# Kernel tuning notes

Hardware: AMD Instinct MI355X
Metric: run time of the kernel (lower is better)

Reference implementation:

```python
import jax, jax.numpy as jnp
from jax import lax
import numpy as np

D_MODEL = 1024
BATCH = 16
SEQ = 256
DEPTH = 2
DEC_BATCH = 4
DEC_SEQ = 2048
PAST_LEN = 512

GRID_W = 64
HEAD_DIM = 64
H_A = 8
KVH_A = 2
H_B = 4
H_C = 4
WINDOW = 128
BLOCK = 128
NA_ROWS = 8
NA_COLS = 16
ROPE_BASE = 10000.0
N_EXPERTS = 16
CAPACITY_FACTOR = 2
D_FF = 1024
LN_EPS = 1e-6


F32 = jnp.float32


def _split_sizes():
    qa, kva = H_A * HEAD_DIM, KVH_A * HEAD_DIM
    b, c = H_B * HEAD_DIM, H_C * HEAD_DIM
    return [qa, kva, kva, b, b, b, c, c, c, c]


def _layernorm(x, g, b):
    xf = x.astype(F32)
    mu = xf.mean(-1, keepdims=True)
    var = jnp.square(xf - mu).mean(-1, keepdims=True)
    return ((xf - mu) * lax.rsqrt(var + LN_EPS) * g.astype(F32) + b.astype(F32)).astype(x.dtype)


def _modulation(cond, w, b):
    m = jax.nn.silu(cond) @ w + b
    return [p[:, None, :] for p in jnp.split(m, 6, axis=-1)]


def _project(h, w_in):
    bsz, L = h.shape[:2]
    pts = np.cumsum(_split_sizes())[:-1].tolist()
    qa, ka, va, qb, kb, vb, qc, kc, vc, gc = jnp.split(h @ w_in, pts, axis=-1)
    hd = lambda t, n: t.reshape(bsz, L, n, HEAD_DIM)
    return (hd(qa, H_A), hd(ka, KVH_A), hd(va, KVH_A), hd(qb, H_B), hd(kb, H_B), hd(vb, H_B),
            hd(qc, H_C), hd(kc, H_C), hd(vc, H_C), gc)


def _axial_rope(x):
    L = x.shape[1]
    t = np.arange(L)
    row, col = t // GRID_W, t % GRID_W
    half = HEAD_DIM // 2
    inv = 1.0 / (ROPE_BASE ** (np.arange(0, half, 2) / half))

    def rot(xp, pos):
        ang = jnp.asarray(pos[:, None] * inv[None, :], F32)
        cos, sin = jnp.cos(ang)[None, :, None, :], jnp.sin(ang)[None, :, None, :]
        x1, x2 = jnp.split(xp.astype(F32), 2, axis=-1)
        return jnp.concatenate([x1 * cos - x2 * sin, x1 * sin + x2 * cos], -1)

    xr, xc = jnp.split(x, 2, axis=-1)
    return jnp.concatenate([rot(xr, row), rot(xc, col)], -1).astype(x.dtype)


def _to_blocks(x):
    bsz, L = x.shape[:2]
    return jnp.moveaxis(x.reshape(bsz, L // BLOCK, BLOCK, *x.shape[2:]), 1, 0)


def _from_blocks(x):
    x = jnp.moveaxis(x, 0, 1)
    return x.reshape(x.shape[0], -1, *x.shape[3:])


def _gqa_attn(q, k, v, mask=None, sink=None):
    bsz, Q, H, d = q.shape
    kvh = k.shape[2]
    g = H // kvh
    qg = q.reshape(bsz, Q, kvh, g, d)
    s = jnp.einsum('bqhgd,bkhd->bhgqk', qg, k).astype(F32) * (d ** -0.5)
    if mask is not None:
        s = jnp.where(mask, s, -jnp.inf)
    m = s.max(-1, keepdims=True)
    if sink is not None:
        sk = sink.astype(F32).reshape(kvh, g, 1, 1)
        m = jnp.maximum(m, sk)
    p = jnp.exp(s - m)
    den = p.sum(-1, keepdims=True)
    if sink is not None:
        den = den + jnp.exp(sk - m)
    o = jnp.einsum('bhgqk,bkhd->bqhgd', (p / den).astype(v.dtype), v)
    return o.reshape(bsz, Q, H, d)


def _ctx_attn(q, k, v, sink=None):
    out = lax.map(lambda qb: _gqa_attn(qb, k, v, None, sink), _to_blocks(q))
    return _from_blocks(out)


def _window_attn_latent(q, k, v, kc, vc, sink):
    bsz, L = q.shape[:2]
    nb = L // BLOCK
    Lc = kc.shape[1]

    def windows(t):
        tb = jnp.pad(t, [(0, 0), (BLOCK, BLOCK), (0, 0), (0, 0)]).reshape(bsz, nb + 2, BLOCK, *t.shape[2:])
        return jnp.moveaxis(jnp.concatenate([tb[:, :-2], tb[:, 1:-1], tb[:, 2:]], axis=2), 1, 0)

    qi = np.arange(nb)[:, None, None] * BLOCK + np.arange(BLOCK)[None, :, None]
    kj = np.arange(nb)[:, None, None] * BLOCK - BLOCK + np.arange(3 * BLOCK)[None, None, :]
    band = (np.abs(qi - kj) <= WINDOW) & (kj >= 0) & (kj < L)
    full = jnp.asarray(np.concatenate([band, np.ones((nb, BLOCK, Lc), bool)], -1))

    def blk(args):
        qb, kb, vb, mb = args
        return _gqa_attn(qb, jnp.concatenate([kb, kc], 1), jnp.concatenate([vb, vc], 1), mb, sink)

    out = lax.map(blk, (_to_blocks(q), windows(k), windows(v), full))
    return _from_blocks(out)


def _na_indices(L):
    rows = L // GRID_W
    kh, kw = min(NA_ROWS, rows), min(NA_COLS, GRID_W)
    t = np.arange(L)
    r, c = t // GRID_W, t % GRID_W
    rs = np.clip(r - kh // 2, 0, rows - kh)
    cs = np.clip(c - kw // 2, 0, GRID_W - kw)
    kr = rs[:, None, None] + np.arange(kh)[None, :, None]
    kc = cs[:, None, None] + np.arange(kw)[None, None, :]
    kr, kc = np.broadcast_arrays(kr, kc)
    idx = (kr * GRID_W + kc).reshape(L, kh * kw)
    dr = (kr - r[:, None, None]).reshape(L, -1) + NA_ROWS - 1
    dc = (kc - c[:, None, None]).reshape(L, -1) + NA_COLS - 1
    return idx, dr, dc


def _na_latent(q, k, v, kc, vc, rpb):
    bsz, L, H, d = q.shape
    nb = L // BLOCK
    idx, dr, dc = _na_indices(L)
    K = idx.shape[1]
    bias = jnp.moveaxis(rpb[:, dr, dc].reshape(H, nb, BLOCK, K), 1, 0)
    scale = d ** -0.5

    def blk(args):
        qb, ib, bb = args
        kn, vn = k[:, ib], v[:, ib]
        s_nb = jnp.einsum('bqhd,bqkhd->bhqk', qb, kn).astype(F32) * scale + bb.astype(F32)
        s_cx = jnp.einsum('bqhd,bkhd->bhqk', qb, kc).astype(F32) * scale
        p = jax.nn.softmax(jnp.concatenate([s_nb, s_cx], -1), axis=-1).astype(v.dtype)
        return (jnp.einsum('bhqk,bqkhd->bqhd', p[..., :K], vn)
                + jnp.einsum('bhqk,bkhd->bqhd', p[..., K:], vc))

    out = lax.map(blk, (_to_blocks(q), jnp.asarray(idx.reshape(nb, BLOCK, K), jnp.int32), bias))
    return _from_blocks(out)


def _retention_dir(q, k, v, log_gamma, s0):
    j = np.arange(BLOCK).astype(np.float32)
    rel = j[:, None] - j[None, :]
    lg = log_gamma.astype(F32)
    dmat = jnp.where(jnp.asarray(rel >= 0), jnp.exp(lg[:, None, None] * np.maximum(rel, 0.0)), 0.0)
    xi = jnp.exp(lg[None, :] * (j[:, None] + 1.0))
    zeta = jnp.exp(lg[None, :] * (BLOCK - 1.0 - j)[:, None])
    g_chunk = jnp.exp(lg * BLOCK)

    def step(S, args):
        qc, kc, vc = args
        inner = jnp.einsum('bhij,bjhe->bihe', jnp.einsum('bihd,bjhd->bhij', qc, kc) * dmat, vc)
        cross = jnp.einsum('bihd,bhde->bihe', qc, S) * xi[None, :, :, None]
        S = S * g_chunk[None, :, None, None] + jnp.einsum('bjhd,bjhe->bhde', kc * zeta[None, :, :, None], vc)
        return S, inner + cross

    S, out = lax.scan(step, s0.astype(F32), (_to_blocks(q), _to_blocks(k), _to_blocks(v)))
    return _from_blocks(out), S


def _retention(q, k, v, lg, s0_f, s0_b):
    qf, kf, vf = q.astype(F32), k.astype(F32) * (HEAD_DIM ** -0.5), v.astype(F32)
    of, sf = _retention_dir(qf, kf, vf, lg[0], s0_f)
    ob, sb = _retention_dir(qf[:, ::-1], kf[:, ::-1], vf[:, ::-1], lg[1], s0_b)
    return of + ob[:, ::-1], sf, sb


def _retention_out(o, g, gn_w):
    mu = o.mean(-1, keepdims=True)
    var = jnp.square(o - mu).mean(-1, keepdims=True)
    on = ((o - mu) * lax.rsqrt(var + LN_EPS)).reshape(*g.shape) * gn_w.astype(F32)
    return (jax.nn.silu(g.astype(F32)) * on).astype(g.dtype)


def _mixer_context(h, w_in, w_out, sink, lg, gn_w):
    bsz, L = h.shape[:2]
    qa, ka, va, qb, kb, vb, qc, kc, vc, gc = _project(h, w_in)
    oa = _ctx_attn(qa, ka, va, sink)
    ob = _ctx_attn(qb, kb, vb)
    z = jnp.zeros((bsz, H_C, HEAD_DIM, HEAD_DIM), F32)
    oc, sf, sb = _retention(qc, kc, vc, lg, z, z)
    cat = jnp.concatenate([oa.reshape(bsz, L, -1), ob.reshape(bsz, L, -1), _retention_out(oc, gc, gn_w)], -1)
    return cat @ w_out, (ka, va, kb, vb, jnp.stack([sf, sb], 1))


def _mixer_latent(h, cak, cav, cbk, cbv, cst, w_in, w_out, sink, rpb, lg, gn_w):
    bsz, L = h.shape[:2]
    qa, ka, va, qb, kb, vb, qc, kc, vc, gc = _project(h, w_in)
    oa = _window_attn_latent(_axial_rope(qa), _axial_rope(ka), va, cak, cav, sink)
    ob = _na_latent(qb, kb, vb, cbk, cbv, rpb)
    oc, _, _ = _retention(qc, kc, vc, lg, cst[:, 0], cst[:, 1])
    cat = jnp.concatenate([oa.reshape(bsz, L, -1), ob.reshape(bsz, L, -1), _retention_out(oc, gc, gn_w)], -1)
    return cat @ w_out


def _expert_choice(h, w_router, w_gate_up, w_down):
    n = h.shape[1]
    cap = CAPACITY_FACTOR * n // N_EXPERTS
    aff = jax.nn.softmax((h @ w_router).astype(F32), axis=-1)
    gate, idx = lax.top_k(jnp.swapaxes(aff, 1, 2), cap)

    def per_request(hb, ib, gb):
        xe = hb[ib]
        a, b = jnp.split(jnp.einsum('ecd,edf->ecf', xe, w_gate_up), 2, axis=-1)
        ye = jnp.einsum('ecf,efd->ecd', jax.nn.silu(a) * b, w_down) * gb[..., None].astype(hb.dtype)
        return jnp.zeros_like(hb).at[ib.reshape(-1)].add(ye.reshape(-1, hb.shape[-1]))

    return jax.vmap(per_request)(h, idx, gate)


def setup_inputs(seed: int = 0) -> dict:
    key = jax.random.key(seed)
    ks = jax.random.split(key, 26)
    beta = (8 * DEPTH) ** -0.25
    d_in = sum(_split_sizes())
    nrm = lambda k, shape, s=1.0: jax.random.normal(k, shape, F32) * s
    dec0 = jnp.asarray(np.log(-np.log(1.0 - 2.0 ** (-5.0 - np.arange(H_C)))), F32)
    return {
        "x_prompt": nrm(ks[0], (BATCH, SEQ, D_MODEL)),
        "x_sample": nrm(ks[1], (DEC_BATCH, DEC_SEQ, D_MODEL)),
        "cache_attn_a_k": nrm(ks[2], (DEC_BATCH, DEPTH, PAST_LEN, KVH_A, HEAD_DIM)),
        "cache_attn_a_v": nrm(ks[3], (DEC_BATCH, DEPTH, PAST_LEN, KVH_A, HEAD_DIM)),
        "cache_attn_b_k": nrm(ks[4], (DEC_BATCH, DEPTH, PAST_LEN, H_B, HEAD_DIM)),
        "cache_attn_b_v": nrm(ks[5], (DEC_BATCH, DEPTH, PAST_LEN, H_B, HEAD_DIM)),
        "state_ret": nrm(ks[6], (DEC_BATCH, DEPTH, 2, H_C, HEAD_DIM, HEAD_DIM)),
        "c": nrm(ks[7], (DEC_BATCH, D_MODEL)),
        "c_ctx": nrm(ks[8], (D_MODEL,)),
        "w_ada": nrm(ks[9], (DEPTH, D_MODEL, 6 * D_MODEL), 0.5 * D_MODEL ** -0.5),
        "b_ada": nrm(ks[10], (DEPTH, 6 * D_MODEL), 0.01),
        "w_in": nrm(ks[11], (DEPTH, D_MODEL, d_in), D_MODEL ** -0.5),
        "w_out": nrm(ks[12], (DEPTH, D_MODEL, D_MODEL), beta * D_MODEL ** -0.5),
        "attn_sink": nrm(ks[13], (DEPTH, H_A), 0.5),
        "na_rpb": nrm(ks[14], (DEPTH, H_B, 2 * NA_ROWS - 1, 2 * NA_COLS - 1), 0.5),
        "ret_decay": jnp.broadcast_to(dec0, (DEPTH, 2, H_C)) + nrm(ks[15], (DEPTH, 2, H_C), 0.05),
        "ret_gn": 1.0 + nrm(ks[16], (DEPTH, H_C * HEAD_DIM), 0.02),
        "ln1_g": 1.0 + nrm(ks[17], (DEPTH, D_MODEL), 0.02),
        "ln1_b": nrm(ks[18], (DEPTH, D_MODEL), 0.01),
        "ln2_g": 1.0 + nrm(ks[19], (DEPTH, D_MODEL), 0.02),
        "ln2_b": nrm(ks[20], (DEPTH, D_MODEL), 0.01),
# ... rest of the reference not shown
```

## Files before the change

### kernel.hip

```cpp
#include <hip/hip_runtime.h>
#include <hip/hip_cooperative_groups.h>
#include <cstdio>
namespace cg = cooperative_groups;

#define DI __device__ __forceinline__
typedef short bf16x8 __attribute__((ext_vector_type(8)));
typedef float f32x16 __attribute__((ext_vector_type(16)));
typedef __bf16 bf2_t __attribute__((ext_vector_type(2)));
typedef float f2_t __attribute__((ext_vector_type(2)));
typedef unsigned short u16;
typedef unsigned u32x4 __attribute__((ext_vector_type(4)));
typedef float f32x4 __attribute__((ext_vector_type(4)));
typedef float f32x2 __attribute__((ext_vector_type(2)));

#define MFMA(a, b, c) __builtin_amdgcn_mfma_f32_32x32x16_bf16((a), (b), (c), 0, 0, 0)

#define PROBE 0
constexpr int NTOK = 12288;
constexpr int NCTX = 4096;
constexpr int DM = 1024;
constexpr int DIN = 2560;
constexpr int LDT = 72;
constexpr int LDT2 = 136;
constexpr int NROWS_E = 1536;
// ... 176 lines not shown
    SB();                                                                                \
    G_FRAG(0, SA, SBB, 2);                                                               \
    SB();                                                                                \
    G_MFMA(1);                                                                           \
    SB();                                                                                \
    G_FRAG(1, SA, SBB, 3);                                                               \
    SB();                                                                                \
    G_MFMA(0);                                                                           \
    SB();                                                                                \
    G_MFMA(1);                                                                           \
    SB();                                                                                \
  }

  G_LOAD(0);
  __syncthreads();
#pragma unroll 1
  for (int s = s0; s < s_end; s += s_step) {
    f32x16 acc[4];
#pragma unroll
    for (int a = 0; a < 4; ++a)
#pragma unroll
      for (int i = 0; i < 16; ++i) acc[a][i] = 0.f;
    const int sn = s + s_step;
    const bool has_next = sn < s_end;
    const u16 *n0 = apb0, *n1 = apb1, *n2 = apb2, *n3 = apb3;
    const float* nbp = bp;
    if (has_next) setup(sn, a_r0, a_c, b_n4, b_kq, n0, n1, n2, n3, nbp);
#pragma unroll 1
    for (int kt = 0; kt < 16; kt += 2) {
      G_STAGE(sA0, sB0);
      __syncthreads();
      G_LOAD(kt + 1);
      G_COMPUTE(sA0, sB0);
      G_STAGE(sA1, sB1);
      __syncthreads();
      {
        int kn = kt + 2;
        if (kt == 14) { apb0 = n0; apb1 = n1; apb2 = n2; apb3 = n3; bp = nbp; kn = 0; }
        G_LOAD(kn);
      }
      G_COMPUTE(sA1, sB1);
    }
    epi(s, acc, w, r, h);
  }
  __syncthreads();
#undef G_LOAD
#undef G_STAGE
#undef G_COMPUTE
#undef G_FRAG
#undef G_MFMA
}
#undef SB

template <bool CONTIG, class Setup, class Epi>
DI void gemm_phase(char* smem, int s0, int s_end, int s_step, Setup setup, int ldb, Epi epi) {
  asm volatile("" : "+s"(s_end));
  if (s0 >= s_end) return;
  constexpr int LDK = 40;
  u16* sA0 = (u16*)smem;
  u16* sB0 = sA0 + 256 * LDK;
  u16* sA1 = sB0 + 128 * LDK;
  u16* sB1 = sA1 + 256 * LDK;
  const int tid = otid(), lane = tid & 63, w = tid >> 6, r = lane & 31, h = lane >> 5;
  const int a_r0 = tid >> 2, a_c = (tid & 3) * 8;
  const int b_n4 = tid & 31, b_kq = tid >> 5;
  const u16 *apb0, *apb1, *apb2, *apb3;
  const float* bp;
  setup(s0, a_r0, a_c, b_n4, b_kq, apb0, apb1, apb2, apb3, bp);

  u32x4 pa0, pa1, pa2, pa3;
  f32x4 pb[4];

#define G_LOAD(KT)                                                                       \
  {                                                                                      \
    const int k0_ = (KT) * 32;                                                           \
    pa0 = *(const u32x4*)(apb0 + k0_);                                                   \
    pa1 = *(const u32x4*)((CONTIG ? apb0 + 64 * DM : apb1) + k0_);                       \
    pa2 = *(const u32x4*)((CONTIG ? apb0 + 128 * DM : apb2) + k0_);                      \
    pa3 = *(const u32x4*)((CONTIG ? apb0 + 192 * DM : apb3) + k0_);                      \
    _Pragma("unroll") for (int i_ = 0; i_ < 4; ++i_) pb[i_] = *(const f32x4*)(bp + (size_t)(k0_ + i_) * ldb); \
  }
#define G_STAGE(SA, SBB)                                                                 \
  {                                                                                      \
    *(u32x4*)&SA[(a_r0)*LDK + a_c] = pa0;                                                \
    *(u32x4*)&SA[(a_r0 + 64) * LDK + a_c] = pa1;                                         \
    *(u32x4*)&SA[(a_r0 + 128) * LDK + a_c] = pa2;                                        \
    *(u32x4*)&SA[(a_r0 + 192) * LDK + a_c] = pa3;                                        \
    _Pragma("unroll") for (int j_ = 0; j_ < 4; ++j_) {                                   \
      uint2 pk_;                                                                         \
      pk_.x = pack2(pb[0][j_], pb[1][j_]);                                               \
      pk_.y = pack2(pb[2][j_], pb[3][j_]);                                               \
      *(uint2*)&SBB[(j_ * 32 + b_n4) * LDK + b_kq * 4] = pk_;                            \
    }                                                                                    \
  }
  const int aoff = (w * 64 + r) * LDK + 8 * h, boff = r * LDK + 8 * h;
#define G_FRAG(FA, FB, SA, SBB, KS)                                                      \
  {                                                                                      \
    FA[0] = *(const bf16x8*)(SA + aoff + (KS) * 16);                                     \
    FA[1] = *(const bf16x8*)(SA + aoff + 32 * LDK + (KS) * 16);                          \
    FB[0] = *(const bf16x8*)(SBB + boff + (KS) * 16);                                    \
    FB[1] = *(const bf16x8*)(SBB + boff + 32 * LDK + (KS) * 16);                         \
    FB[2] = *(const bf16x8*)(SBB + boff + 64 * LDK + (KS) * 16);                         \
    FB[3] = *(const bf16x8*)(SBB + boff + 96 * LDK + (KS) * 16);                         \
  }
#define G_MFMA(FA, FB)                                                                   \
  {                                                                                      \
    _Pragma("unroll") for (int mt_ = 0; mt_ < 2; ++mt_)                                  \
    _Pragma("unroll") for (int nt_ = 0; nt_ < 4; ++nt_) acc[mt_][nt_] = MFMA(FA[mt_], FB[nt_], acc[mt_][nt_]); \
  }
#define SB() __builtin_amdgcn_sched_barrier(0)
#define G_COMPUTE(SA, SBB)                                                               \
  {                                                                                      \
    bf16x8 fa0[2], fb0[4];                                                               \
    G_FRAG(fa0, fb0, SA, SBB, 0);                                                        \
    SB();                                                                                \
    G_MFMA(fa0, fb0);                                                                    \
    SB();                                                                                \
    G_FRAG(fa0, fb0, SA, SBB, 1);                                                        \
    SB();                                                                                \
    G_MFMA(fa0, fb0);                                                                    \
    SB();                                                                                \
  }

  G_LOAD(0);
  __syncthreads();
#pragma unroll 1
  for (int s = s0; s < s_end; s += s_step) {
    f32x16 acc[2][4];
#pragma unroll
    for (int a = 0; a < 2; ++a)
#pragma unroll
      for (int b = 0; b < 4; ++b)
#pragma unroll
        for (int i = 0; i < 16; ++i) acc[a][b][i] = 0.f;
    const int sn = s + s_step;
    const bool has_next = sn < s_end;
    const u16 *n0 = apb0, *n1 = apb1, *n2 = apb2, *n3 = apb3;
    const float* nbp = bp;
    if (has_next) setup(sn, a_r0, a_c, b_n4, b_kq, n0, n1, n2, n3, nbp);
#pragma unroll 1
    for (int kt = 0; kt < 32; kt += 2) {
      G_STAGE(sA0, sB0);
      __syncthreads();
      G_LOAD(kt + 1);
      G_COMPUTE(sA0, sB0);
      G_STAGE(sA1, sB1);
      __syncthreads();
      {
        int kn = kt + 2;
        if (kt == 30) { apb0 = n0; apb1 = n1; apb2 = n2; apb3 = n3; bp = nbp; kn = 0; }
        G_LOAD(kn);
      }
      G_COMPUTE(sA1, sB1);
    }
    epi(s, acc, w, r, h);
  }
  __syncthreads();
#undef G_LOAD
#undef G_STAGE
#undef G_COMPUTE
#undef G_FRAG
#undef G_MFMA
}

DI void load4x4(const void* base, int stride, bool isf32, int rq, int c4, float v[4][4]) {
  if (isf32) {
#pragma unroll
    for (int i = 0; i < 4; ++i) {
      const float4 x = *(const float4*)((const float*)base + (size_t)(4 * rq + i) * stride + 4 * c4);
      v[i][0] = x.x; v[i][1] = x.y; v[i][2] = x.z; v[i][3] = x.w;
    }
  } else {
#pragma unroll
    for (int i = 0; i < 4; ++i) {
      const uint2 x = *(const uint2*)((const u16*)base + (size_t)(4 * rq + i) * stride + 4 * c4);
      v[i][0] = bflo(x.x); v[i][1] = bfhi(x.x); v[i][2] = bflo(x.y); v[i][3] = bfhi(x.y);
    }
  }
}
DI void store_n(u16* dst, int ld, int row0, int rq, int c4, const float v[4][4]) {
#pragma unroll
  for (int i = 0; i < 4; ++i) {
    uint2 pk = {pack2(v[i][0], v[i][1]), pack2(v[i][2], v[i][3])};
    *(uint2*)&dst[(row0 + 4 * rq + i) * ld + 4 * c4] = pk;
  }
}
DI void store_t(u16* dst, int ld, int col0, int rq, int c4, const float v[4][4], const float s[4]) {
#pragma unroll
  for (int j = 0; j < 4; ++j) {
    uint2 pk = {pack2(v[0][j] * s[0], v[1][j] * s[1]), pack2(v[2][j] * s[2], v[3][j] * s[3])};
    *(uint2*)&dst[(4 * c4 + j) * ld + col0 + 4 * rq] = pk;
  }
}

DI void attn_load(const u16* kp, const u16* vp, int stride, int rq, int c4, uint2 (&k)[4], uint2 (&v)[4]) {
#pragma unroll
  for (int i = 0; i < 4; ++i) {
    k[i] = *(const uint2*)(kp + (size_t)(4 * rq + i) * stride + 4 * c4);
    v[i] = *(const uint2*)(vp + (size_t)(4 * rq + i) * stride + 4 * c4);
  }
}
DI void attn_stage(u16* sK, u16* sVT, int rq, int c4, const uint2 (&k)[4], const uint2 (&v)[4]) {
#pragma unroll
  for (int i = 0; i < 4; ++i) *(uint2*)&sK[(4 * rq + i) * LDT + 4 * c4] = k[i];
  uint2 t0, t1, t2, t3;
  t0.x = (v[0].x & 0xffffu) | (v[1].x << 16);          t0.y = (v[2].x & 0xffffu) | (v[3].x << 16);
  t1.x = (v[0].x >> 16) | (v[1].x & 0xffff0000u);      t1.y = (v[2].x >> 16) | (v[3].x & 0xffff0000u);
  t2.x = (v[0].y & 0xffffu) | (v[1].y << 16);          t2.y = (v[2].y & 0xffffu) | (v[3].y << 16);
  t3.x = (v[0].y >> 16) | (v[1].y & 0xffff0000u);      t3.y = (v[2].y >> 16) | (v[3].y & 0xffff0000u);
  const int qs = 4 * (rq ^ ((c4 >> 1) & 7));
  *(uint2*)&sVT[(4 * c4 + 0) * LDT + qs] = t0;
// ... 162 lines not shown
      scond[idx] = silu(v);
    }
    __syncthreads();
    const int j = jb * 256 + tid;
    const float* wp = p.w_ada + ((size_t)l * DM + ks * 64) * 6144 + j;
    float a[5] = {0.f, 0.f, 0.f, 0.f, 0.f};
#pragma unroll 8
    for (int k = 0; k < 64; ++k) {
      const float wv = wp[(size_t)k * 6144];
#pragma unroll
      for (int c = 0; c < 5; ++c) a[c] += scond[c * 64 + k] * wv;
    }
    const float bias = (ks == 0) ? p.b_ada[l * 6144 + j] : 0.f;
#pragma unroll
    for (int c = 0; c < 5; ++c) unsafeAtomicAdd(&p.MOD[(l * 5 + c) * 6144 + j], a[c] + bias);
  }
}

DI int cond_of(int T) { return T < NCTX ? 0 : 1 + ((T - NCTX) >> 11); }

DI void cvt_f32_bf16(const float* s, u16* d, int n4, int gtid, int gsz) {
  for (int i = gtid; i < n4; i += gsz) {
    const float4 x = *(const float4*)(s + (size_t)i * 4);
    uint2 pk = {pack2(x.x, x.y), pack2(x.z, x.w)};
    *(uint2*)(d + (size_t)i * 4) = pk;
  }
}
DI void phase0b(const Params& p) {
  const int tid = otid(), lane = tid & 63, w = tid >> 6;
  {
    const int gtid = blockIdx.x * 256 + tid, gsz = gridDim.x * 256;
    cvt_f32_bf16(p.cak, p.CAK, 4 * 2 * 512 * 128 / 4, gtid, gsz);
    cvt_f32_bf16(p.cav, p.CAV, 4 * 2 * 512 * 128 / 4, gtid, gsz);
    cvt_f32_bf16(p.cbk, p.CBK, 4 * 2 * 512 * 256 / 4, gtid, gsz);
    cvt_f32_bf16(p.cbv, p.CBV, 4 * 2 * 512 * 256 / 4, gtid, gsz);
  }
  for (int T = blockIdx.x * 4 + w; T < NTOK; T += gridDim.x * 4) {
    const float* mod = p.MOD + (size_t)cond_of(T) * 6144;
    const float* xr = (T < NCTX) ? (p.x_prompt + (size_t)T * DM) : (p.x_sample + (size_t)(T - NCTX) * DM);
#pragma unroll
    for (int i = 0; i < 4; ++i) {
      const int k = 256 * i + 4 * lane;
      const float4 x = *(const float4*)(xr + k);
      const float4 sc = *(const float4*)(mod + 1024 + k), sh = *(const float4*)(mod + k);
      uint2 pk = {pack2(x.x * (1.f + sc.x) + sh.x, x.y * (1.f + sc.y) + sh.y), pack2(x.z * (1.f + sc.z) + sh.z, x.w * (1.f + sc.w) + sh.w)};
      *(uint2*)(p.H2 + (size_t)T * DM + k) = pk;
    }
  }
}

DI void phase1(const Params& p, char* smem, int l) {
  const float* W = p.w_in + (size_t)l * DM * DIN;
  const int xcd = blockIdx.x & 7, nloc = gridDim.x >> 3;
  auto setup = [&](int s, int ar0, int ac, int n4, int kq, const u16*& q0, const u16*& q1, const u16*& q2, const u16*& q3, const float*& bp) {
    const int tm = 6 * xcd + s % 6, tn = s / 6;
    const u16* ab = p.H2 + ((size_t)tm * 256 + ar0) * DM + ac;
    q0 = ab; q1 = ab + 64 * DM; q2 = ab + 128 * DM; q3 = ab + 192 * DM;
    bp = W + tn * 128 + 4 * n4 + (size_t)(kq * 4) * DIN;
  };
  auto epi = [&](int s, f32x16(&acc)[2][4], int w, int r, int h) {
    int hq = h;
    asm volatile("" : "+v"(hq));
    const int tm = 6 * xcd + s % 6, tn = s / 6;
    const int m0 = tm * 256, n0 = tn * 128;
    const bool lat = m0 >= NCTX;
    const bool rope = lat && (n0 < 640);
    const int n = n0 + 4 * r;
    const int q = (r >> 2) & 3;
#pragma unroll
    for (int mt = 0; mt < 2; ++mt)
#pragma unroll
    for (int i = 0; i < 16; ++i) {
      const int T = m0 + w * 64 + mt * 32 + crow(i, hq);
      float v0 = acc[mt][0][i], v1 = acc[mt][1][i], v2 = acc[mt][2][i], v3 = acc[mt][3][i];
      if (rope) {
        const int t = (T - NCTX) & 2047;
        const int pos = (q < 2) ? (t >> 6) : (t & 63);
        const int jf = 4 * (r & 3);
        const float4 cs = *(const float4*)(p.ROPE + pos * 16 + jf), sn = *(const float4*)(p.ROPE + 1024 + pos * 16 + jf);
        const float o0 = __shfl_xor(v0, 4), o1 = __shfl_xor(v1, 4), o2 = __shfl_xor(v2, 4), o3 = __shfl_xor(v3, 4);
        if (q & 1) { v0 = o0 * sn.x + v0 * cs.x; v1 = o1 * sn.y + v1 * cs.y; v2 = o2 * sn.z + v2 * cs.z; v3 = o3 * sn.w + v3 * cs.w; }
        else { v0 = v0 * cs.x - o0 * sn.x; v1 = v1 * cs.y - o1 * sn.y; v2 = v2 * cs.z - o2 * sn.z; v3 = v3 * cs.w - o3 * sn.w; }
      }
      uint2 pk = {pack2(v0, v1), pack2(v2, v3)};
      *(uint2*)(p.QKV + (size_t)T * DIN + n) = pk;
      if (!lat) {
        const int b = T >> 8, t = T & 255;
        const float4 vv = {v0, v1, v2, v3};
        if (n0 == 512) *(float4*)(p.out + OFF_AK + ((size_t)(b * 2 + l) * 256 + t) * 128 + (n - 512)) = vv;
        else if (n0 == 640) *(float4*)(p.out + OFF_AV + ((size_t)(b * 2 + l) * 256 + t) * 128 + (n - 640)) = vv;
        else if (n0 == 1024 || n0 == 1152) *(float4*)(p.out + OFF_BK + ((size_t)(b * 2 + l) * 256 + t) * 256 + (n - 1024)) = vv;
        else if (n0 == 1280 || n0 == 1408) *(float4*)(p.out + OFF_BV + ((size_t)(b * 2 + l) * 256 + t) * 256 + (n - 1280)) = vv;
      }
      if ((i & 3) == 3) __builtin_amdgcn_sched_barrier(0);
    }
  };
  gemm_phase<true>(smem, blockIdx.x >> 3, 120, nloc, setup, DIN, epi);
}

DI float ret_lg(const Params& p, int l, int dir, int head) { return -__expf(p.decay[(l * 2 + dir) * 4 + head]); }

DI size_t kvs_slot(int req, int head, int dir, int c) { return ((size_t)((req * 4 + head) * 2 + dir) * 16 + c) * 4096; }

DI void retkv_item(const Params& p, char* smem, int l, int req, int head, int c) {
  u16* sKTf = (u16*)smem;
  u16* sKTb = sKTf + 64 * LDT2;
  u16* sVT = sKTb + 64 * LDT2;
  const int tid = otid(), lane = tid & 63, w = tid >> 6, r = lane & 31, h = lane >> 5;
  const int rq = tid >> 4, c4 = tid & 15;
  const int T0 = (req < 16 ? req * 256 : NCTX + (req - 16) * 2048) + c * 128;
  const float lgf = ret_lg(p, l, 0, head), lgb = ret_lg(p, l, 1, head);
  const float one4[4] = {1.f, 1.f, 1.f, 1.f};
  __syncthreads();
#pragma unroll
  for (int half = 0; half < 2; ++half) {
    float v[4][4];
    float sf[4], sb[4];
#pragma unroll
    for (int i = 0; i < 4; ++i) {
      const int j = half * 64 + 4 * rq + i;
      sf[i] = 0.125f * __expf(lgf * (float)(127 - j));
      sb[i] = 0.125f * __expf(lgb * (float)j);
    }
    load4x4(p.QKV + (size_t)(T0 + half * 64) * DIN + 1792 + head * 64, DIN, false, rq, c4, v);
    store_t(sKTf, LDT2, half * 64, rq, c4, v, sf);
    store_t(sKTb, LDT2, half * 64, rq, c4, v, sb);
    load4x4(p.QKV + (size_t)(T0 + half * 64) * DIN + 2048 + head * 64, DIN, false, rq, c4, v);
    store_t(sVT, LDT2, half * 64, rq, c4, v, one4);
  }
  __syncthreads();
  const int dir = w >> 1, mt = w & 1;
  const u16* sKT = dir ? sKTb : sKTf;
  f32x16 acc[2];
#pragma unroll
  for (int nt = 0; nt < 2; ++nt)
#pragma unroll
    for (int i = 0; i < 16; ++i) acc[nt][i] = 0.f;
#pragma unroll
  for (int ks = 0; ks < 8; ++ks) {
    const bf16x8 fa = *(const bf16x8*)&sKT[(mt * 32 + r) * LDT2 + ks * 16 + 8 * h];
#pragma unroll
    for (int nt = 0; nt < 2; ++nt) {
      const bf16x8 fb = *(const bf16x8*)&sVT[(nt * 32 + r) * LDT2 + ks * 16 + 8 * h];
      acc[nt] = MFMA(fa, fb, acc[nt]);
    }
  }
  float* dst = p.KVS + kvs_slot(req, head, dir, c);
#pragma unroll
  for (int nt = 0; nt < 2; ++nt)
#pragma unroll
// ... 219 lines not shown
      for (int ks = 0; ks < 4; ++ks) {
        const uint4 q = qraw[ks];
        const bf16x8 qsf = mk8(pack2(bflo(q.x) * xf, bfhi(q.x) * xf), pack2(bflo(q.y) * xf, bfhi(q.y) * xf),
                               pack2(bflo(q.z) * xf, bfhi(q.z) * xf), pack2(bflo(q.w) * xf, bfhi(q.w) * xf));
        const bf16x8 qsb = mk8(pack2(bflo(q.x) * xb, bfhi(q.x) * xb), pack2(bflo(q.y) * xb, bfhi(q.y) * xb),
                               pack2(bflo(q.z) * xb, bfhi(q.z) * xb), pack2(bflo(q.w) * xb, bfhi(q.w) * xb));
#pragma unroll
        for (int d = 0; d < 2; ++d) {
          const bf16x8 sf = *(const bf16x8*)&sSTf[(d * 32 + r) * LDT + ks * 16 + 8 * h];
          const bf16x8 sb = *(const bf16x8*)&sSTb[(d * 32 + r) * LDT + ks * 16 + 8 * h];
          O[d] = MFMA(sf, qsf, O[d]);
          O[d] = MFMA(sb, qsb, O[d]);
        }
      }
    }
    float sum = 0.f;
#pragma unroll
    for (int d = 0; d < 2; ++d)
#pragma unroll
      for (int i = 0; i < 16; ++i) sum += O[d][i];
    sum += __shfl_xor(sum, 32);
    const float mu = sum * (1.f / 64.f);
    float vs = 0.f;
#pragma unroll
    for (int d = 0; d < 2; ++d)
#pragma unroll
      for (int i = 0; i < 16; ++i) { const float t = O[d][i] - mu; vs += t * t; }
    vs += __shfl_xor(vs, 32);
    const float rstd = rsqrtf(vs * (1.f / 64.f) + 1e-6f);
    const u16* grow = p.QKV + (size_t)(T0 + qi) * DIN + 2304 + head * 64;
    const float* gnw = p.gn + l * 256 + head * 64;
    u16* orow = p.CAT + (size_t)(T0 + qi) * DM + 768 + head * 64;
#pragma unroll
    for (int d = 0; d < 2; ++d)
#pragma unroll
      for (int g = 0; g < 4; ++g) {
        const int e = d * 32 + 8 * g + 4 * h;
        const uint2 gr = *(const uint2*)(grow + e);
        const float4 gw = *(const float4*)(gnw + e);
        const float o0 = silu(bflo(gr.x)) * (O[d][4 * g + 0] - mu) * rstd * gw.x;
        const float o1 = silu(bfhi(gr.x)) * (O[d][4 * g + 1] - mu) * rstd * gw.y;
        const float o2 = silu(bflo(gr.y)) * (O[d][4 * g + 2] - mu) * rstd * gw.z;
        const float o3 = silu(bfhi(gr.y)) * (O[d][4 * g + 3] - mu) * rstd * gw.w;
        uint2 pk = {pack2(o0, o1), pack2(o2, o3)};
        *(uint2*)(orow + e) = pk;
      }
  }
}

DI void phase3(const Params& p, char* smem, int l, const float* xc, const float* xl) {
  const float* W = p.w_out + (size_t)l * DM * DM;
  u16* PREB = (u16*)p.PRE;
  const int xcd = blockIdx.x & 7, nloc = gridDim.x >> 3;
  auto setup = [&](int s, int ar0, int ac, int n4, int kq, const u16*& q0, const u16*& q1, const u16*& q2, const u16*& q3, const float*& bp) {
    const int tm = 6 * xcd + s % 6, tn = s / 6;
    const u16* ab = p.CAT + ((size_t)tm * 256 + ar0) * DM + ac;
    q0 = ab; q1 = ab + 64 * DM; q2 = ab + 128 * DM; q3 = ab + 192 * DM;
    bp = W + tn * 128 + 4 * n4 + (size_t)(kq * 4) * DM;
  };
  auto epi = [&](int s, f32x16(&acc)[2][4], int w, int r, int h) {
    int hq = h;
    asm volatile("" : "+v"(hq));
    const int tm = 6 * xcd + s % 6, tn = s / 6;
    const int m0 = tm * 256, n0 = tn * 128;
    const float* g1 = p.MOD + (size_t)(l * 5 + cond_of(m0)) * 6144 + 2048 + n0 + 4 * r;
    const float g0 = g1[0], g1v = g1[1], g2 = g1[2], g3 = g1[3];
#pragma unroll
    for (int mt = 0; mt < 2; ++mt)
#pragma unroll
    for (int i = 0; i < 16; ++i) {
      const int ml = w * 64 + mt * 32 + crow(i, hq);
      uint2 pk = {pack2(g0 * acc[mt][0][i], g1v * acc[mt][1][i]), pack2(g2 * acc[mt][2][i], g3 * acc[mt][3][i])};
      *(uint2*)(PREB + (size_t)(m0 + ml) * DM + n0 + 4 * r) = pk;
      if ((i & 3) == 3) __builtin_amdgcn_sched_barrier(0);
    }
  };
  gemm_phase<true>(smem, blockIdx.x >> 3, 48, nloc, setup, DM, epi);
}

DI void phase4(const Params& p, char* smem, int l, const float* xc, const float* xl) {
  float* swr = (float*)smem;
  const int tid = otid(), lane = tid & 63, w = tid >> 6;
  __syncthreads();
  for (int idx = tid; idx < 4096; idx += 256) {
    const float4 x = *(const float4*)(p.w_router + (size_t)l * DM * 16 + idx * 4);
    const int k = idx >> 2, e = (idx & 3) * 4;
    swr[(e + 0) * DM + k] = x.x; swr[(e + 1) * DM + k] = x.y; swr[(e + 2) * DM + k] = x.z; swr[(e + 3) * DM + k] = x.w;
  }
  __syncthreads();
  const float* lg = p.ln1g + l * DM;
  const float* lb = p.ln1b + l * DM;
  const int rstride = gridDim.x * 4;
  uint2 nprb[4];
  float4 nxi[4];
  {
    const int T0 = blockIdx.x * 4 + w;
    if (T0 < NTOK) {
      const float* xr0 = (T0 < NCTX) ? (xc + (size_t)T0 * DM) : (xl + (size_t)(T0 - NCTX) * DM);
#pragma unroll
      for (int i = 0; i < 4; ++i) {
        nprb[i] = *(const uint2*)((const u16*)p.PRE + (size_t)T0 * DM + 256 * i + 4 * lane);
        nxi[i] = *(const float4*)(xr0 + 256 * i + 4 * lane);
      }
    }
  }
  for (int T = blockIdx.x * 4 + w; T < NTOK; T += rstride) {
    const float* mod = p.MOD + (size_t)(l * 5 + cond_of(T)) * 6144;
    float4 x[4];
    float s = 0.f;
#pragma unroll
    for (int i = 0; i < 4; ++i) {
      const uint2 prb = nprb[i];
      const float4 xi = nxi[i];
      const float4 pr = {bflo(prb.x), bfhi(prb.x), bflo(prb.y), bfhi(prb.y)};
      x[i].x = ALPHA * xi.x + pr.x; x[i].y = ALPHA * xi.y + pr.y; x[i].z = ALPHA * xi.z + pr.z; x[i].w = ALPHA * xi.w + pr.w;
      s += x[i].x + x[i].y + x[i].z + x[i].w;
    }
    {
      const int Tn = T + rstride;
      if (Tn < NTOK) {
        const float* xrn = (Tn < NCTX) ? (xc + (size_t)Tn * DM) : (xl + (size_t)(Tn - NCTX) * DM);
#pragma unroll
        for (int i = 0; i < 4; ++i) {
          nprb[i] = *(const uint2*)((const u16*)p.PRE + (size_t)Tn * DM + 256 * i + 4 * lane);
          nxi[i] = *(const float4*)(xrn + 256 * i + 4 * lane);
        }
      }
    }
    const float mu = wave_sum(s) * (1.f / 1024.f);
    float vs = 0.f;
// ... 122 lines not shown
      const int shift = pass * 8;
      __syncthreads();
      hist[tid] = 0u;
      __syncthreads();
#pragma unroll
      for (int q = 0; q < 8; ++q)
        if (q < per && (key[q] & mask) == prefix) atomicAdd(&hist[(key[q] >> shift) & 255u], 1u);
      __syncthreads();
      const unsigned hv = hist[tid];
      unsigned total;
      const unsigned incl = block_incl_scan(hv, wsum, lane, w, total);
      const unsigned above = total - incl;
      if (above < remaining && remaining <= above + hv) { bc[0] = (unsigned)tid; bc[1] = remaining - above; }
      __syncthreads();
      const unsigned bsel = bc[0];
      remaining = bc[1];
      prefix |= bsel << shift;
      mask |= 0xFFu << shift;
    }
    const unsigned thr = prefix;
    unsigned ceq = 0u;
#pragma unroll
    for (int q = 0; q < 8; ++q) ceq += (q < per && key[q] == thr) ? 1u : 0u;
    unsigned tot;
    unsigned eq_before = block_incl_scan(ceq, wsum, lane, w, tot) - ceq;
    unsigned selmask = 0u, nsel = 0u;
#pragma unroll
    for (int q = 0; q < 8; ++q) {
      if (q < per) {
        const bool eq = key[q] == thr;
        const bool sel = (key[q] > thr) || (eq && eq_before < remaining);
        eq_before += eq ? 1u : 0u;
        selmask |= sel ? (1u << q) : 0u;
        nsel += sel ? 1u : 0u;
      }
    }
    unsigned row = block_incl_scan(nsel, wsum, lane, w, tot) - nsel;
#pragma unroll
    for (int q = 0; q < 8; ++q) {
      if (q < per && ((selmask >> q) & 1u)) {
        const int tok = base + tid * per + q;
        const int rr = e * NROWS_E + rowbase + (int)row;
        p.SELTOK[rr] = tok;
        p.SELGATE[rr] = __uint_as_float(key[q]);
        p.INV[(size_t)tok * 16 + e] = rr;
        ++row;
      }
    }
  }
}

DI void phase6(const Params& p, char* smem, int l) {
  const int xcd = blockIdx.x & 7, nloc = gridDim.x >> 3;
  auto setup = [&](int s, int ar0, int ac, int n4, int kq, const u16*& q0, const u16*& q1, const u16*& q2, const u16*& q3, const float*& bp) {
    const int e = 2 * xcd + s / 96, rem = s % 96, tn = rem / 6, tm = rem % 6;
    const int* tok = p.SELTOK + e * NROWS_E + tm * 256 + ar0;
    q0 = p.H2 + (size_t)tok[0] * DM + ac; q1 = p.H2 + (size_t)tok[64] * DM + ac;
    q2 = p.H2 + (size_t)tok[128] * DM + ac; q3 = p.H2 + (size_t)tok[192] * DM + ac;
    bp = p.w_gu + ((size_t)l * 16 + e) * DM * 2048 + ((n4 >> 4) & 1) * 1024 + tn * 64 + 4 * (n4 & 15) + (size_t)(kq * 4) * 2048;
  };
  auto epi = [&](int s, f32x16(&acc)[2][4], int w, int r, int h) {
    int hq = h;
    asm volatile("" : "+v"(hq));
    const int e = 2 * xcd + s / 96, rem = s % 96, tn = rem / 6, tm = rem % 6;
    const int m0 = tm * 256, f0 = tn * 64;
    u16* act = p.ACT + ((size_t)e * NROWS_E + m0) * DM;
#pragma unroll
    for (int mt = 0; mt < 2; ++mt)
#pragma unroll
    for (int i = 0; i < 16; ++i) {
      const int ml = w * 64 + mt * 32 + crow(i, hq);
      const float a0 = acc[mt][0][i], a1 = acc[mt][1][i], a2 = acc[mt][2][i], a3 = acc[mt][3][i];
      const bool lo = r < 16;
      const float s0 = lo ? a2 : a0, s1 = lo ? a3 : a1;
      const float r0 = __shfl_xor(s0, 16), r1 = __shfl_xor(s1, 16);
      const float g0 = lo ? a0 : r0, g1 = lo ? a1 : r1;
      const float v0 = lo ? r0 : a2, v1 = lo ? r1 : a3;
      *(unsigned*)(act + (size_t)ml * DM + f0 + 4 * (r & 15) + (lo ? 0 : 2)) = pack2(silu(g0) * v0, silu(g1) * v1);
      if ((i & 3) == 3) __builtin_amdgcn_sched_barrier(0);
    }
  };
  gemm_phase<false>(smem, blockIdx.x >> 3, 192, nloc, setup, 2048, epi);
}

DI void phase7(const Params& p, char* smem, int l, u16* FF) {
  const int xcd = blockIdx.x & 7, nloc = gridDim.x >> 3;
  auto setup = [&](int s, int ar0, int ac, int n4, int kq, const u16*& q0, const u16*& q1, const u16*& q2, const u16*& q3, const float*& bp) {
    const int e = 2 * xcd + s / 48, rem = s % 48, tn = rem / 6, tm = rem % 6;
    const u16* ab = p.ACT + ((size_t)e * NROWS_E + tm * 256 + ar0) * DM + ac;
    q0 = ab; q1 = ab + 64 * DM; q2 = ab + 128 * DM; q3 = ab + 192 * DM;
    bp = p.w_down + ((size_t)l * 16 + e) * DM * DM + tn * 128 + 4 * n4 + (size_t)(kq * 4) * DM;
  };
  auto epi = [&](int s, f32x16(&acc)[2][4], int w, int r, int h) {
    int hq = h;
    asm volatile("" : "+v"(hq));
    const int e = 2 * xcd + s / 48, rem = s % 48, tn = rem / 6, tm = rem % 6;
    const int m0 = tm * 256, n0 = tn * 128;
    const float* gate = p.SELGATE + e * NROWS_E + m0;
#pragma unroll
    for (int mt = 0; mt < 2; ++mt)
#pragma unroll
    for (int i = 0; i < 16; ++i) {
      const int ml = w * 64 + mt * 32 + crow(i, hq);
      const float g = gate[ml];
      uint2 pk = {pack2(g * acc[mt][0][i], g * acc[mt][1][i]), pack2(g * acc[mt][2][i], g * acc[mt][3][i])};
      *(uint2*)(FF + ((size_t)e * NROWS_E + m0 + ml) * DM + n0 + 4 * r) = pk;
      if ((i & 3) == 3) __builtin_amdgcn_sched_barrier(0);
    }
  };
  gemm_phase<true>(smem, blockIdx.x >> 3, 96, nloc, setup, DM, epi);
}

DI void phase8(const Params& p, int l, float* dst, bool write_h) {
  const int tid = otid(), lane = tid & 63, w = tid >> 6;
  const float* lg = p.ln2g + l * DM;
  const float* lb = p.ln2b + l * DM;
  const int rstride = gridDim.x * 4;
  float4 nxa[4];
  int ninv = -1;
  {
    const int T0 = blockIdx.x * 4 + w;
    if (T0 < NTOK) {
#pragma unroll
      for (int i = 0; i < 4; ++i) nxa[i] = *(const float4*)(p.X + (size_t)T0 * DM + 256 * i + 4 * lane);
      ninv = (lane < 16) ? p.INV[(size_t)T0 * 16 + lane] : -1;
    }
  }
  for (int T = blockIdx.x * 4 + w; T < NTOK; T += rstride) {
    const float* g2 = p.MOD + (size_t)(l * 5 + cond_of(T)) * 6144 + 5120;
    const float* modn = p.MOD + (size_t)(5 + cond_of(T)) * 6144;
    float4 x[4], ff[4], xa[4];
#pragma unroll
    for (int i = 0; i < 4; ++i) { ff[i] = make_float4(0.f, 0.f, 0.f, 0.f); xa[i] = nxa[i]; }
    const int myinv = ninv;
    {
      const int Tn = T + rstride;
      if (Tn < NTOK) {
#pragma unroll
        for (int i = 0; i < 4; ++i) nxa[i] = *(const float4*)(p.X + (size_t)Tn * DM + 256 * i + 4 * lane);
        ninv = (lane < 16) ? p.INV[(size_t)Tn * 16 + lane] : -1;
      }
    }
    unsigned long long sel = __ballot(myinv >= 0);
#pragma unroll 1
    while (sel) {
      int rows[4];
#pragma unroll
      for (int q = 0; q < 4; ++q) {
        if (sel) {
          const int e = __ffsll((long long)sel) - 1;
          sel &= sel - 1;
          rows[q] = __shfl(myinv, e);
        } else {
          rows[q] = -1;
        }
      }
      uint2 y[4][4];
#pragma unroll
      for (int q = 0; q < 4; ++q) {
        const u16* yr = p.YE + (size_t)(rows[q] >= 0 ? rows[q] : 0) * DM + 4 * lane;
#pragma unroll
        for (int i = 0; i < 4; ++i) y[q][i] = *(const uint2*)(yr + 256 * i);
      }
// ... 131 lines not shown
```

Before: 1.369 ms.

## Prefetch B tiles two steps ahead and stage rope and gate tables in LDS

```diff
diff --git a/kernel.hip b/kernel.hip
--- a/kernel.hip
+++ b/kernel.hip
@@ -252,8 +252,8 @@
 }
 #undef SB
 
-template <bool CONTIG, class Setup, class Epi>
-DI void gemm_phase(char* smem, int s0, int s_end, int s_step, Setup setup, int ldb, Epi epi) {
+template <bool CONTIG, class Setup, class Epi, class Pre>
+DI void gemm_phase(char* smem, int s0, int s_end, int s_step, Setup setup, int ldb, Epi epi, Pre pre) {
   asm volatile("" : "+s"(s_end));
   if (s0 >= s_end) return;
   constexpr int LDK = 40;
@@ -264,23 +264,28 @@
   const int tid = otid(), lane = tid & 63, w = tid >> 6, r = lane & 31, h = lane >> 5;
   const int a_r0 = tid >> 2, a_c = (tid & 3) * 8;
   const int b_n4 = tid & 31, b_kq = tid >> 5;
-  const u16 *apb0, *apb1, *apb2, *apb3;
-  const float* bp;
-  setup(s0, a_r0, a_c, b_n4, b_kq, apb0, apb1, apb2, apb3, bp);
+  const u16* abase;
+  const float* bbase;
+  unsigned ao0, ao1, ao2, ao3, bo;
+  setup(s0, a_r0, a_c, b_n4, b_kq, abase, ao0, ao1, ao2, ao3, bbase, bo);
 
   u32x4 pa0, pa1, pa2, pa3;
-  f32x4 pb[4];
-
-#define G_LOAD(KT)                                                                       \
+  f32x4 pbA[4], pbB[4];
+
+#define G_LOADA(KT)                                                                      \
   {                                                                                      \
     const int k0_ = (KT) * 32;                                                           \
-    pa0 = *(const u32x4*)(apb0 + k0_);                                                   \
-    pa1 = *(const u32x4*)((CONTIG ? apb0 + 64 * DM : apb1) + k0_);                       \
-    pa2 = *(const u32x4*)((CONTIG ? apb0 + 128 * DM : apb2) + k0_);                      \
-    pa3 = *(const u32x4*)((CONTIG ? apb0 + 192 * DM : apb3) + k0_);                      \
-    _Pragma("unroll") for (int i_ = 0; i_ < 4; ++i_) pb[i_] = *(const f32x4*)(bp + (size_t)(k0_ + i_) * ldb); \
-  }
-#define G_STAGE(SA, SBB)                                                                 \
+    pa0 = *(const u32x4*)(abase + k0_ + (size_t)ao0);                                    \
+    pa1 = *(const u32x4*)(abase + k0_ + (size_t)(CONTIG ? ao0 + 64u * DM : ao1));        \
+    pa2 = *(const u32x4*)(abase + k0_ + (size_t)(CONTIG ? ao0 + 128u * DM : ao2));       \
+    pa3 = *(const u32x4*)(abase + k0_ + (size_t)(CONTIG ? ao0 + 192u * DM : ao3));       \
+  }
+#define G_LOADB(PB, BP, KT)                                                              \
+  {                                                                                      \
+    const int k0_ = (KT) * 32;                                                           \
+    _Pragma("unroll") for (int i_ = 0; i_ < 4; ++i_) PB[i_] = *(const f32x4*)((BP) + (size_t)(k0_ + i_) * ldb + (size_t)bo); \
+  }
+#define G_STAGE(SA, SBB, PB)                                                               \
   {                                                                                      \
     *(u32x4*)&SA[(a_r0)*LDK + a_c] = pa0;                                                \
     *(u32x4*)&SA[(a_r0 + 64) * LDK + a_c] = pa1;                                         \
@@ -288,8 +293,8 @@
     *(u32x4*)&SA[(a_r0 + 192) * LDK + a_c] = pa3;                                        \
     _Pragma("unroll") for (int j_ = 0; j_ < 4; ++j_) {                                   \
       uint2 pk_;                                                                         \
-      pk_.x = pack2(pb[0][j_], pb[1][j_]);                                               \
-      pk_.y = pack2(pb[2][j_], pb[3][j_]);                                               \
+      pk_.x = pack2(PB[0][j_], PB[1][j_]);                                               \
+      pk_.y = pack2(PB[2][j_], PB[3][j_]);                                               \
       *(uint2*)&SBB[(j_ * 32 + b_n4) * LDK + b_kq * 4] = pk_;                            \
     }                                                                                    \
   }
@@ -322,7 +327,9 @@
     SB();                                                                                \
   }
 
-  G_LOAD(0);
+  G_LOADA(0);
+  G_LOADB(pbA, bbase, 0);
+  G_LOADB(pbB, bbase, 1);
   __syncthreads();
 #pragma unroll 1
   for (int s = s0; s < s_end; s += s_step) {
@@ -333,30 +340,40 @@
       for (int b = 0; b < 4; ++b)
 #pragma unroll
         for (int i = 0; i < 16; ++i) acc[a][b][i] = 0.f;
+    pre(s, tid);
     const int sn = s + s_step;
     const bool has_next = sn < s_end;
-    const u16 *n0 = apb0, *n1 = apb1, *n2 = apb2, *n3 = apb3;
-    const float* nbp = bp;
-    if (has_next) setup(sn, a_r0, a_c, b_n4, b_kq, n0, n1, n2, n3, nbp);
+    const u16* nabase = abase;
+    const float* nbbase = bbase;
+    unsigned n0 = ao0, n1 = ao1, n2 = ao2, n3 = ao3, nbo = bo;
+    if (has_next) setup(sn, a_r0, a_c, b_n4, b_kq, nabase, n0, n1, n2, n3, nbbase, nbo);
 #pragma unroll 1
     for (int kt = 0; kt < 32; kt += 2) {
-      G_STAGE(sA0, sB0);
+      G_STAGE(sA0, sB0, pbA);
       __syncthreads();
-      G_LOAD(kt + 1);
+      G_LOADA(kt + 1);
+      {
+        const bool last = (kt == 30);
+        const float* bq = last ? nbbase : bbase;
+        const int kb = last ? 0 : kt + 2;
+        G_LOADB(pbA, bq, kb);
+      }
       G_COMPUTE(sA0, sB0);
-      G_STAGE(sA1, sB1);
+      G_STAGE(sA1, sB1, pbB);
       __syncthreads();
       {
-        int kn = kt + 2;
-        if (kt == 30) { apb0 = n0; apb1 = n1; apb2 = n2; apb3 = n3; bp = nbp; kn = 0; }
-        G_LOAD(kn);
+        int ka = kt + 2, kb = kt + 3;
+        if (kt == 30) { abase = nabase; ao0 = n0; ao1 = n1; ao2 = n2; ao3 = n3; bbase = nbbase; ka = 0; kb = 1; }
+        G_LOADA(ka);
+        G_LOADB(pbB, bbase, kb);
       }
       G_COMPUTE(sA1, sB1);
     }
     epi(s, acc, w, r, h);
   }
   __syncthreads();
-#undef G_LOAD
+#undef G_LOADA
+#undef G_LOADB
 #undef G_STAGE
 #undef G_COMPUTE
 #undef G_FRAG
@@ -625,11 +642,14 @@
 DI void phase1(const Params& p, char* smem, int l) {
   const float* W = p.w_in + (size_t)l * DM * DIN;
   const int xcd = blockIdx.x & 7, nloc = gridDim.x >> 3;
-  auto setup = [&](int s, int ar0, int ac, int n4, int kq, const u16*& q0, const u16*& q1, const u16*& q2, const u16*& q3, const float*& bp) {
+  float* sR = (float*)(smem + 61440);
+  for (int idx = otid(); idx < 2048; idx += 256) sR[idx] = p.ROPE[idx];
+  auto setup = [&](int s, int ar0, int ac, int n4, int kq, const u16*& ab, unsigned& o0, unsigned& o1, unsigned& o2, unsigned& o3, const float*& bb, unsigned& bo) {
     const int tm = 6 * xcd + s % 6, tn = s / 6;
-    const u16* ab = p.H2 + ((size_t)tm * 256 + ar0) * DM + ac;
-    q0 = ab; q1 = ab + 64 * DM; q2 = ab + 128 * DM; q3 = ab + 192 * DM;
-    bp = W + tn * 128 + 4 * n4 + (size_t)(kq * 4) * DIN;
+    ab = p.H2 + (size_t)tm * 256 * DM;
+    o0 = (unsigned)(ar0 * DM + ac); o1 = o0 + 64u * DM; o2 = o0 + 128u * DM; o3 = o0 + 192u * DM;
+    bb = W + tn * 128;
+    bo = (unsigned)(4 * n4 + kq * 4 * DIN);
   };
   auto epi = [&](int s, f32x16(&acc)[2][4], int w, int r, int h) {
     int hq = h;
@@ -650,7 +670,7 @@
         const int t = (T - NCTX) & 2047;
         const int pos = (q < 2) ? (t >> 6) : (t & 63);
         const int jf = 4 * (r & 3);
-        const float4 cs = *(const float4*)(p.ROPE + pos * 16 + jf), sn = *(const float4*)(p.ROPE + 1024 + pos * 16 + jf);
+        const float4 cs = *(const float4*)(sR + pos * 16 + jf), sn = *(const float4*)(sR + 1024 + pos * 16 + jf);
         const float o0 = __shfl_xor(v0, 4), o1 = __shfl_xor(v1, 4), o2 = __shfl_xor(v2, 4), o3 = __shfl_xor(v3, 4);
         if (q & 1) { v0 = o0 * sn.x + v0 * cs.x; v1 = o1 * sn.y + v1 * cs.y; v2 = o2 * sn.z + v2 * cs.z; v3 = o3 * sn.w + v3 * cs.w; }
         else { v0 = v0 * cs.x - o0 * sn.x; v1 = v1 * cs.y - o1 * sn.y; v2 = v2 * cs.z - o2 * sn.z; v3 = v3 * cs.w - o3 * sn.w; }
@@ -668,7 +688,7 @@
       if ((i & 3) == 3) __builtin_amdgcn_sched_barrier(0);
     }
   };
-  gemm_phase<true>(smem, blockIdx.x >> 3, 120, nloc, setup, DIN, epi);
+  gemm_phase<true>(smem, blockIdx.x >> 3, 120, nloc, setup, DIN, epi, [](int, int) {});
 }
 
 DI float ret_lg(const Params& p, int l, int dir, int head) { return -__expf(p.decay[(l * 2 + dir) * 4 + head]); }
@@ -994,11 +1014,12 @@
   const float* W = p.w_out + (size_t)l * DM * DM;
   u16* PREB = (u16*)p.PRE;
   const int xcd = blockIdx.x & 7, nloc = gridDim.x >> 3;
-  auto setup = [&](int s, int ar0, int ac, int n4, int kq, const u16*& q0, const u16*& q1, const u16*& q2, const u16*& q3, const float*& bp) {
+  auto setup = [&](int s, int ar0, int ac, int n4, int kq, const u16*& ab, unsigned& o0, unsigned& o1, unsigned& o2, unsigned& o3, const float*& bb, unsigned& bo) {
     const int tm = 6 * xcd + s % 6, tn = s / 6;
-    const u16* ab = p.CAT + ((size_t)tm * 256 + ar0) * DM + ac;
-    q0 = ab; q1 = ab + 64 * DM; q2 = ab + 128 * DM; q3 = ab + 192 * DM;
-    bp = W + tn * 128 + 4 * n4 + (size_t)(kq * 4) * DM;
+    ab = p.CAT + (size_t)tm * 256 * DM;
+    o0 = (unsigned)(ar0 * DM + ac); o1 = o0 + 64u * DM; o2 = o0 + 128u * DM; o3 = o0 + 192u * DM;
+    bb = W + tn * 128;
+    bo = (unsigned)(4 * n4 + kq * 4 * DM);
   };
   auto epi = [&](int s, f32x16(&acc)[2][4], int w, int r, int h) {
     int hq = h;
@@ -1017,7 +1038,7 @@
       if ((i & 3) == 3) __builtin_amdgcn_sched_barrier(0);
     }
   };
-  gemm_phase<true>(smem, blockIdx.x >> 3, 48, nloc, setup, DM, epi);
+  gemm_phase<true>(smem, blockIdx.x >> 3, 48, nloc, setup, DM, epi, [](int, int) {});
 }
 
 DI void phase4(const Params& p, char* smem, int l, const float* xc, const float* xl) {
@@ -1246,12 +1267,14 @@
 
 DI void phase6(const Params& p, char* smem, int l) {
   const int xcd = blockIdx.x & 7, nloc = gridDim.x >> 3;
-  auto setup = [&](int s, int ar0, int ac, int n4, int kq, const u16*& q0, const u16*& q1, const u16*& q2, const u16*& q3, const float*& bp) {
+  auto setup = [&](int s, int ar0, int ac, int n4, int kq, const u16*& ab, unsigned& o0, unsigned& o1, unsigned& o2, unsigned& o3, const float*& bb, unsigned& bo) {
     const int e = 2 * xcd + s / 96, rem = s % 96, tn = rem / 6, tm = rem % 6;
     const int* tok = p.SELTOK + e * NROWS_E + tm * 256 + ar0;
-    q0 = p.H2 + (size_t)tok[0] * DM + ac; q1 = p.H2 + (size_t)tok[64] * DM + ac;
-    q2 = p.H2 + (size_t)tok[128] * DM + ac; q3 = p.H2 + (size_t)tok[192] * DM + ac;
-    bp = p.w_gu + ((size_t)l * 16 + e) * DM * 2048 + ((n4 >> 4) & 1) * 1024 + tn * 64 + 4 * (n4 & 15) + (size_t)(kq * 4) * 2048;
+    ab = p.H2;
+    o0 = (unsigned)(tok[0] * DM + ac); o1 = (unsigned)(tok[64] * DM + ac);
+    o2 = (unsigned)(tok[128] * DM + ac); o3 = (unsigned)(tok[192] * DM + ac);
+    bb = p.w_gu + ((size_t)l * 16 + e) * DM * 2048 + tn * 64;
+    bo = (unsigned)(((n4 >> 4) & 1) * 1024 + 4 * (n4 & 15) + kq * 4 * 2048);
   };
   auto epi = [&](int s, f32x16(&acc)[2][4], int w, int r, int h) {
     int hq = h;
@@ -1274,35 +1297,42 @@
       if ((i & 3) == 3) __builtin_amdgcn_sched_barrier(0);
     }
   };
-  gemm_phase<false>(smem, blockIdx.x >> 3, 192, nloc, setup, 2048, epi);
+  gemm_phase<false>(smem, blockIdx.x >> 3, 192, nloc, setup, 2048, epi, [](int, int) {});
 }
 
 DI void phase7(const Params& p, char* smem, int l, u16* FF) {
   const int xcd = blockIdx.x & 7, nloc = gridDim.x >> 3;
-  auto setup = [&](int s, int ar0, int ac, int n4, int kq, const u16*& q0, const u16*& q1, const u16*& q2, const u16*& q3, const float*& bp) {
+  auto setup = [&](int s, int ar0, int ac, int n4, int kq, const u16*& ab, unsigned& o0, unsigned& o1, unsigned& o2, unsigned& o3, const float*& bb, unsigned& bo) {
     const int e = 2 * xcd + s / 48, rem = s % 48, tn = rem / 6, tm = rem % 6;
-    const u16* ab = p.ACT + ((size_t)e * NROWS_E + tm * 256 + ar0) * DM + ac;
-    q0 = ab; q1 = ab + 64 * DM; q2 = ab + 128 * DM; q3 = ab + 192 * DM;
-    bp = p.w_down + ((size_t)l * 16 + e) * DM * DM + tn * 128 + 4 * n4 + (size_t)(kq * 4) * DM;
+    ab = p.ACT + ((size_t)e * NROWS_E + tm * 256) * DM;
+    o0 = (unsigned)(ar0 * DM + ac); o1 = o0 + 64u * DM; o2 = o0 + 128u * DM; o3 = o0 + 192u * DM;
+    bb = p.w_down + ((size_t)l * 16 + e) * DM * DM + tn * 128;
+    bo = (unsigned)(4 * n4 + kq * 4 * DM);
+  };
+  float* sG = (float*)(smem + 61440);
+  int par = 1;
+  auto pre = [&](int s, int tid) {
+    par ^= 1;
+    const int e = 2 * xcd + s / 48, rem = s % 48, tm = rem % 6;
+    sG[par * 256 + tid] = p.SELGATE[e * NROWS_E + tm * 256 + tid];
   };
   auto epi = [&](int s, f32x16(&acc)[2][4], int w, int r, int h) {
     int hq = h;
     asm volatile("" : "+v"(hq));
     const int e = 2 * xcd + s / 48, rem = s % 48, tn = rem / 6, tm = rem % 6;
     const int m0 = tm * 256, n0 = tn * 128;
-    const float* gate = p.SELGATE + e * NROWS_E + m0;
 #pragma unroll
     for (int mt = 0; mt < 2; ++mt)
 #pragma unroll
     for (int i = 0; i < 16; ++i) {
       const int ml = w * 64 + mt * 32 + crow(i, hq);
-      const float g = gate[ml];
+      const float g = sG[par * 256 + ml];
       uint2 pk = {pack2(g * acc[mt][0][i], g * acc[mt][1][i]), pack2(g * acc[mt][2][i], g * acc[mt][3][i])};
       *(uint2*)(FF + ((size_t)e * NROWS_E + m0 + ml) * DM + n0 + 4 * r) = pk;
       if ((i & 3) == 3) __builtin_amdgcn_sched_barrier(0);
     }
   };
-  gemm_phase<true>(smem, blockIdx.x >> 3, 96, nloc, setup, DM, epi);
+  gemm_phase<true>(smem, blockIdx.x >> 3, 96, nloc, setup, DM, epi, pre);
 }
 
 DI void phase8(const Params& p, int l, float* dst, bool write_h) {
```

Result: faster. 1.336 ms (-2.4%).
